# Optimization experiments

Measured on AMD Instinct MI355X. Metric: run time of the kernel, lower is better.

## Reference

```python
import math
import jax
import jax.numpy as jnp
from jax import lax

D_MODEL = 1024
BATCH = 1
SEQ = 16384
DEPTH = 4

GRID_W = 64
CTX_LEN = 256
N_BRANCH = 3
BRANCH_WIDTH = 512
EPS = 1e-6

LRU_WIDTH = 512
LRU_HEADS = 8
LRU_HEAD_DIM = LRU_WIDTH // LRU_HEADS
LRU_C = 8.0
CONV_W = 4
CONV_LEFT = 2
CONV_RIGHT = CONV_W - 1 - CONV_LEFT

RWKV_WIDTH = 512
RWKV_HEAD_DIM = 64
RWKV_HEADS = RWKV_WIDTH // RWKV_HEAD_DIM
DECAY_LORA = 64
ICLR_LORA = 64
GATE_LORA = 128
RWKV_IN = 3 * RWKV_WIDTH + 2 * DECAY_LORA + 2 * ICLR_LORA + GATE_LORA
RWKV_GN_EPS = 64e-5

S5_WIDTH = 512
S5_GROUP = 16
S5_GROUPS = S5_WIDTH // S5_GROUP
S5_STATE = 64

N_IN = 2 * LRU_WIDTH + RWKV_IN + S5_WIDTH + N_BRANCH * D_MODEL

FFN_HIDDEN = -(-8 * D_MODEL // (3 * 256)) * 256


def rms_norm(x, g):
    xf = x.astype(jnp.float32)
    y = xf * lax.rsqrt(jnp.mean(xf * xf, axis=-1, keepdims=True) + EPS)
    return (y * g.astype(jnp.float32)).astype(x.dtype)


def modulate(xn, shift, scale):
    return xn * (1.0 + scale) + shift


def to_col_major(t, rows):
    b, l, ch = t.shape
    return t.reshape(b, rows, GRID_W, ch).transpose(0, 2, 1, 3).reshape(b, l, ch)


def to_raster(t, rows):
    b, l, ch = t.shape
    return t.reshape(b, GRID_W, rows, ch).transpose(0, 2, 1, 3).reshape(b, l, ch)


def conv_centred(x, w, bias):
    l = x.shape[1]
    xp = jnp.pad(x, ((0, 0), (CONV_LEFT, CONV_RIGHT), (0, 0)))
    out = bias + w[0] * xp[:, 0:l]
    for j in range(1, CONV_W):
        out = out + w[j] * xp[:, j:j + l]
    return out


def _lin_combine(e1, e2):
    a1, b1 = e1
    a2, b2 = e2
    return a1 * a2, a2 * b1 + b2


def linear_scan(a, b, h0, reverse):
    j = -1 if reverse else 0
    b = b.at[:, j].add(a[:, j] * h0)
    _, h = lax.associative_scan(_lin_combine, (a, b), reverse=reverse, axis=1)
    return h, h[:, 0] if reverse else h[:, -1]


def _complex_combine(e1, e2):
    ar1, ai1, br1, bi1 = e1
    ar2, ai2, br2, bi2 = e2
    return (ar2 * ar1 - ai2 * ai1, ar2 * ai1 + ai2 * ar1,
            ar2 * br1 - ai2 * bi1 + br2, ar2 * bi1 + ai2 * br1 + bi2)


def complex_linear_scan(a_re, a_im, b_re, b_im, h0_re, h0_im, reverse):
    j = -1 if reverse else 0
    b_re = b_re.at[:, j].add(a_re[:, j] * h0_re - a_im[:, j] * h0_im)
    b_im = b_im.at[:, j].add(a_re[:, j] * h0_im + a_im[:, j] * h0_re)
    _, _, h_re, h_im = lax.associative_scan(_complex_combine, (a_re, a_im, b_re, b_im), reverse=reverse, axis=1)
    k = 0 if reverse else -1
    return h_re, h_im, h_re[:, k], h_im[:, k]


def rglru_direction(xc, w_a, b_a, w_x, b_x, lam, h0, reverse):
    b, l, _ = xc.shape
    xh = xc.reshape(b, l, LRU_HEADS, LRU_HEAD_DIM)
    gate_r = jax.nn.sigmoid(jnp.einsum('blhi,hij->blhj', xh, w_a).reshape(b, l, LRU_WIDTH) + b_a)
    gate_i = jax.nn.sigmoid(jnp.einsum('blhi,hij->blhj', xh, w_x).reshape(b, l, LRU_WIDTH) + b_x)
    log_a = -LRU_C * gate_r * jax.nn.softplus(-lam)
    a = jnp.exp(log_a)
    u = jnp.sqrt(-jnp.expm1(2.0 * log_a)) * (gate_i * xc)
    return linear_scan(a, u, h0, reverse)


def mixer_rglru(xa, ga, conv_w, conv_b, w_a, b_a, w_x, b_x, lam, h0):
    xc = conv_centred(xa, conv_w, conv_b)
    hs, fins = [], []
    for d in range(2):
        h, f = rglru_direction(xc, w_a[d], b_a[d], w_x[d], b_x[d], lam[d], h0[d], d == 1)
        hs.append(h)
        fins.append(f)
    return jax.nn.gelu(ga) * (hs[0] + hs[1]), jnp.stack(fins)


def token_shift(z, mu):
    zp = jnp.pad(z, ((0, 0), (1, 1), (0, 0)))
    return z + mu * (0.5 * (zp[:, :-2] + zp[:, 2:]) - z)


def wkv7_scan(r, w, k, v, kk, iclr, s0, reverse):
    def step(s, inp):
        r_t, w_t, k_t, v_t, kk_t, a_t = inp
        sa = jnp.einsum('bhvk,bhk->bhv', s, kk_t)
        s = (s * w_t[:, :, None, :] - sa[..., None] * (kk_t * a_t)[:, :, None, :]
             + v_t[..., None] * k_t[:, :, None, :])
        return s, jnp.einsum('bhvk,bhk->bhv', s, r_t)
    xs = tuple(jnp.moveaxis(t, 1, 0) for t in (r, w, k, v, kk, iclr))
    s_fin, y = lax.scan(step, s0, xs, reverse=reverse)
    return jnp.moveaxis(y, 0, 1), s_fin


def mixer_rwkv7(zb, mu, w0, w2, a0, a2, g2, k_k, k_a, r_k, ln_w, ln_b, s0):
    b, l, _ = zb.shape
    zb = token_shift(zb, mu)
    wdt = RWKV_WIDTH
    r, k, v, wd, ad, gd = jnp.split(
        zb, [wdt, 2 * wdt, 3 * wdt, 3 * wdt + 2 * DECAY_LORA, 3 * wdt + 2 * DECAY_LORA + 2 * ICLR_LORA], axis=-1)

    def heads(t):
        return t.reshape(b, l, RWKV_HEADS, RWKV_HEAD_DIM)

    kk = heads(k * k_k)
    kk = kk * lax.rsqrt(jnp.sum(kk * kk, axis=-1, keepdims=True) + 1e-12)
    r_h, v_h = heads(r), heads(v)
    wd = wd.reshape(b, l, 2, DECAY_LORA)
    ad = ad.reshape(b, l, 2, ICLR_LORA)
    ys, bonuses, fins = [], [], []
    for d in range(2):
        w_log = -jax.nn.softplus(-(w0[d] + jnp.tanh(wd[:, :, d]) @ w2[d])) - 0.5
        decay = jnp.exp(-jnp.exp(w_log))
        iclr = jax.nn.sigmoid(a0[d] + ad[:, :, d] @ a2[d])
        k_d = heads(k * (1.0 + (iclr - 1.0) * k_a))
        y_d, s_d = wkv7_scan(r_h, heads(decay), k_d, v_h, kk, heads(iclr), s0[d], d == 1)
        ys.append(y_d)
        bonuses.append(jnp.sum(r_h * k_d * r_k, axis=-1, keepdims=True) * v_h)
        fins.append(s_d)
    y = ys[0] + ys[1]
    mean = jnp.mean(y, axis=-1, keepdims=True)
    var = jnp.mean(jnp.square(y - mean), axis=-1, keepdims=True)
    y = ((y - mean) * lax.rsqrt(var + RWKV_GN_EPS)).reshape(b, l, wdt) * ln_w + ln_b
    y = y + (bonuses[0] + bonuses[1]).reshape(b, l, wdt)
    g = jax.nn.sigmoid(gd) @ g2
    return y * g, jnp.stack(fins)


def s5_direction(u, lam_re, lam_im, log_step, b_re, b_im, c_re, c_im, h0_re, h0_im, reverse):
    step = jnp.exp(log_step)[:, None]
    x_re, ang = lam_re * step, lam_im * step
    mag = jnp.exp(x_re)
    lb_re, lb_im = mag * jnp.cos(ang), mag * jnp.sin(ang)
    nr = jnp.expm1(x_re) * jnp.cos(ang) - 2.0 * jnp.square(jnp.sin(0.5 * ang))
    den = lam_re * lam_re + lam_im * lam_im
    f_re = (nr * lam_re + lb_im * lam_im) / den
    f_im = (lb_im * lam_re - nr * lam_im) / den
    bb_re = f_re[..., None] * b_re - f_im[..., None] * b_im
    bb_im = f_re[..., None] * b_im + f_im[..., None] * b_re
    bu_re = jnp.einsum('blgc,gpc->blgp', u, bb_re)
    bu_im = jnp.einsum('blgc,gpc->blgp', u, bb_im)
    a_re = jnp.broadcast_to(lb_re, bu_re.shape)
    a_im = jnp.broadcast_to(lb_im, bu_im.shape)
    h_re, h_im, fin_re, fin_im = complex_linear_scan(a_re, a_im, bu_re, bu_im, h0_re, h0_im, reverse)
    y = jnp.einsum('blgp,gcp->blgc', h_re, c_re) - jnp.einsum('blgp,gcp->blgc', h_im, c_im)
    return y, jnp.stack([fin_re, fin_im])


def mixer_s5(u, lam_re, lam_im, log_step, b_re, b_im, c_re, c_im, d_skip, w_glu, b_glu, h0):
    b, l, _ = u.shape
    ug = u.reshape(b, l, S5_GROUPS, S5_GROUP)
    ys, fins = [], []
    for d in range(2):
        y_d, f_d = s5_direction(ug, lam_re[d], lam_im[d], log_step[d], b_re[d], b_im[d],
                                c_re[d], c_im[d], h0[d, 0], h0[d, 1], d == 1)
        ys.append(y_d)
        fins.append(f_d)
    y = jax.nn.gelu((ys[0] + ys[1]).reshape(b, l, S5_WIDTH) + d_skip * u)
    return y * jax.nn.sigmoid(y @ w_glu + b_glu), jnp.stack(fins)


def token_mixers(z, lp, h_lru, s_rwkv, h_s5, rows):
    z = z.astype(jnp.float32)
    o1 = LRU_WIDTH
    o2 = 2 * LRU_WIDTH
    o3 = o2 + RWKV_IN
    o4 = o3 + S5_WIDTH
    xa, ga, zb, uc, zg = jnp.split(z, [o1, o2, o3, o4], axis=-1)
    y_a, fin_lru = mixer_rglru(xa, ga, lp['lru_conv_w'], lp['lru_conv_b'], lp['lru_wa'], lp['lru_ba'],
                               lp['lru_wx'], lp['lru_bx'], lp['lru_lam'], h_lru)
    y_b, fin_rwkv = mixer_rwkv7(zb, lp['rwkv_mu'], lp['rwkv_w0'], lp['rwkv_w2'], lp['rwkv_a0'], lp['rwkv_a2'],
                                lp['rwkv_g2'], lp['rwkv_kk'], lp['rwkv_ka'], lp['rwkv_rk'],
                                lp['rwkv_lnw'], lp['rwkv_lnb'], s_rwkv)
    if rows is not None:
        uc = to_col_major(uc, rows)
    y_c, fin_s5 = mixer_s5(uc, lp['s5_lam_re'], lp['s5_lam_im'], lp['s5_log_step'], lp['s5_b_re'],
                           lp['s5_b_im'], lp['s5_c_re'], lp['s5_c_im'], lp['s5_d'], lp['s5_w_glu'],
                           lp['s5_b_glu'], h_s5)
    if rows is not None:
        y_c = to_raster(y_c, rows)
    ys = jnp.stack([y_a, y_b, y_c], axis=2)
    return ys, zg, (fin_lru, fin_rwkv, fin_s5)


def merge_project(ys, zg, w_branch, w_out):
    b, l = ys.shape[:2]
    g = jax.nn.sigmoid(zg).reshape(b, l, N_BRANCH, D_MODEL)
    proj = jnp.einsum('blkw,kwd->blkd', ys, w_branch)
    return jnp.sum(g * proj, axis=2) @ w_out


def swiglu(xn, w_in, w_out):
    gate, up = jnp.split(xn @ w_in, 2, axis=-1)
    return (jax.nn.silu(gate) * up) @ w_out


# ... rest of the reference not shown
```

## Files before the change

kernel.hip:

```cpp
#define TID_MBCNT 1
#include <hip/hip_runtime.h>
#include <hip/hip_cooperative_groups.h>
#include <cstdio>
namespace cg = cooperative_groups;

#define LAS __attribute__((address_space(3)))
#define UNR _Pragma("unroll")
typedef unsigned short bf16_t;
typedef short bf16x8 __attribute__((ext_vector_type(8)));
typedef float f32x4 __attribute__((ext_vector_type(4)));
typedef unsigned u32x2 __attribute__((ext_vector_type(2)));
typedef unsigned u32x4 __attribute__((ext_vector_type(4)));

constexpr int TOK = 16640, NLAYER = 4;
#ifndef SINGLE_LAUNCH
#define SINGLE_LAUNCH 1
#endif
constexpr int NTHR = 512;
constexpr int LDS_STAGE = 131072;
constexpr int LDS_BYTES = LDS_STAGE + 16;

constexpr size_t SZ_TB512 = (size_t)TOK * 512 * 2;
constexpr size_t OFF_H = 0;
constexpr size_t OFF_HN = OFF_H + (size_t)TOK * 1024 * 4;
constexpr size_t OFF_W1 = OFF_HN + (size_t)TOK * 1024 * 2;
constexpr size_t W_INA = OFF_W1;
constexpr size_t W_LRU = W_INA + (size_t)3584 * 1024 * 2;
constexpr size_t W_LORA = W_LRU + (size_t)2048 * 512 * 2;
constexpr size_t W_S5Y = W_LORA + (size_t)2560 * 384 * 2;
constexpr size_t W_S5E = W_S5Y + (size_t)32 * 256 * 512 * 2;
constexpr size_t W_GLU = W_S5E + (size_t)32 * 256 * 256 * 2;
constexpr size_t OFF_YS = W_GLU + (size_t)512 * 512 * 2;
constexpr size_t OFF_ZB = OFF_YS + 3 * SZ_TB512;
constexpr size_t OFF_MISC = OFF_ZB + (size_t)TOK * 2048 * 2;
constexpr size_t M_MODV = OFF_MISC;
constexpr size_t M_PW = M_MODV + (size_t)4 * 2 * 6144 * 4;
constexpr size_t M_BB = M_PW + (size_t)4 * 2 * 32 * 64 * 17 * 2 * 4;
constexpr size_t M_CA = M_BB + (size_t)4 * 2 * 32 * 64 * 16 * 2 * 4;
constexpr size_t M_CB = M_CA + (size_t)2 * 260 * 512 * 4;
constexpr size_t M_HIN = M_CB + (size_t)2 * 260 * 512 * 4;
constexpr size_t M_KT = M_HIN + (size_t)2 * 260 * 512 * 4;
constexpr size_t M_BAR = OFF_MISC + 16777216 - 16384;
constexpr size_t OFF_X = OFF_MISC + 16777216;
constexpr size_t X_ZA = OFF_X;
constexpr size_t X_XC = X_ZA + (size_t)TOK * 1536 * 2;
constexpr size_t X_LA = X_XC + SZ_TB512;
constexpr size_t X_LU = X_LA + 2 * SZ_TB512;
constexpr size_t X_A5 = X_LU + 2 * SZ_TB512;
constexpr size_t X_LW = OFF_X;
constexpr size_t X_IC = X_LW + 2 * SZ_TB512;
constexpr size_t X_G = X_IC + 2 * SZ_TB512;
constexpr size_t X_YD1 = X_G + SZ_TB512;
constexpr size_t X_LORAA = X_YD1 + SZ_TB512;
constexpr size_t X_PQ = X_LORAA + (size_t)TOK * 384 * 2;
constexpr size_t X_SC = X_PQ + (size_t)16 * 64 * 8192 * 4;
constexpr size_t X_ZG = OFF_X;
constexpr size_t X_ACT = OFF_X;
constexpr size_t W_INZG = X_PQ;
constexpr size_t W_BR = W_INZG + (size_t)3072 * 1024 * 2;
constexpr size_t W_OUT = W_BR + (size_t)3 * 1024 * 512 * 2;
constexpr size_t W_FIN = W_OUT + (size_t)1024 * 1024 * 2;
constexpr size_t W_FOUT = W_FIN + (size_t)5632 * 1024 * 2;
constexpr size_t X_M = W_FOUT + (size_t)1024 * 2816 * 2;
constexpr size_t WS_END = X_M + (size_t)TOK * 1024 * 2 + 1048576;

struct Params { const float* in[42]; float* out; unsigned char* ws; };

enum { I_X = 0, I_C, I_CTX, I_CCTX, I_WMOD, I_BMOD, I_NORM1, I_NORM2, I_NORMF, I_WIN, I_CONVW, I_CONVB, I_WA, I_BA, I_WX, I_BX, I_LAM,
       I_MU, I_W0, I_W2, I_A0, I_A2, I_G2, I_KK, I_KA, I_RK, I_LNW, I_LNB, I_S5LRE, I_S5LIM, I_S5STEP, I_S5BRE, I_S5BIM, I_S5CRE, I_S5CIM,
       I_S5D, I_WGLU, I_BGLU, I_WBR, I_WOUT, I_WFIN, I_WFOUT };

__device__ __forceinline__ bf16_t f2bf(float f) { unsigned u = __float_as_uint(f); u += 0x7FFFu + ((u >> 16) & 1u); return (bf16_t)(u >> 16); }
__device__ __forceinline__ float bf2f(bf16_t b) { return __uint_as_float(((unsigned)b) << 16); }
typedef __bf16 bf16x2_t __attribute__((ext_vector_type(2)));
typedef float f32x2_t __attribute__((ext_vector_type(2)));
__device__ __forceinline__ unsigned pack2(float a, float b) { f32x2_t v = {a, b}; bf16x2_t r = __builtin_convertvector(v, bf16x2_t); return __builtin_bit_cast(unsigned, r); }
__device__ __forceinline__ void st4bf(bf16_t* p, float a, float b, float c, float d) { u32x2 w; w.x = pack2(a, b); w.y = pack2(c, d); *(u32x2*)p = w; }
__device__ __forceinline__ void ld4bf(const bf16_t* p, float (&o)[4]) { u32x2 w = *(const u32x2*)p; o[0] = __uint_as_float(w.x << 16); o[1] = __uint_as_float(w.x & 0xFFFF0000u); o[2] = __uint_as_float(w.y << 16); o[3] = __uint_as_float(w.y & 0xFFFF0000u); }
__device__ __forceinline__ void ld8bf(const bf16_t* p, float (&o)[8]) { const u32x4 w = *(const u32x4*)p;
    o[0] = __uint_as_float(w.x << 16); o[1] = __uint_as_float(w.x & 0xFFFF0000u); o[2] = __uint_as_float(w.y << 16); o[3] = __uint_as_float(w.y & 0xFFFF0000u);
    o[4] = __uint_as_float(w.z << 16); o[5] = __uint_as_float(w.z & 0xFFFF0000u); o[6] = __uint_as_float(w.w << 16); o[7] = __uint_as_float(w.w & 0xFFFF0000u); }
__device__ __forceinline__ void st8bf(bf16_t* p, const float (&v)[8]) { u32x4 w; w.x = pack2(v[0], v[1]); w.y = pack2(v[2], v[3]); w.z = pack2(v[4], v[5]); w.w = pack2(v[6], v[7]); *(u32x4*)p = w; }
#ifdef OLD_SIGM
__device__ __forceinline__ float sigm(float x) { return 1.0f / (1.0f + __expf(-x)); }
#else
__device__ __forceinline__ float sigm(float x) { return __builtin_amdgcn_rcpf(1.0f + __expf(-x)); }
#endif
__device__ __forceinline__ float softplusf(float x) { return x > 15.f ? x : __logf(1.0f + __expf(x)); }
__device__ __forceinline__ float gelu_t(float x) { float t = tanhf(0.7978845608028654f * (x + 0.044715f * x * x * x)); return 0.5f * x * (1.0f + t); }
__device__ __forceinline__ float silu(float x) { return x * sigm(x); }
__device__ __forceinline__ int tok_of(int dir, int p) { return dir == 0 ? p : (p < 256 ? 255 - p : 16895 - p); }
__device__ __forceinline__ int s5_tok(int p) { if (p < 256) return p; int q = p - 256; return 256 + (q & 255) * 64 + (q >> 8); }
__device__ __forceinline__ float shx(float v, int o, int lane) { return __int_as_float(__builtin_amdgcn_ds_bpermute((lane ^ o) << 2, __float_as_int(v))); }
__device__ __forceinline__ float wave_sum(float v, int lane) {
#pragma unroll
    for (int o = 32; o >= 1; o >>= 1) v += shx(v, o, lane);
    return v;
}
__device__ __forceinline__ float zshift(const bf16_t* ZB, int tk, int col, float mu) {
    const int lo = tk < 256 ? 0 : 256, hi = tk < 256 ? 256 : TOK;
    const float z = bf2f(ZB[(size_t)tk * 2048 + col]);
    const float zp = (tk - 1 >= lo) ? bf2f(ZB[(size_t)(tk - 1) * 2048 + col]) : 0.f;
    const float zn = (tk + 1 < hi) ? bf2f(ZB[(size_t)(tk + 1) * 2048 + col]) : 0.f;
    return z + mu * (0.5f * (zp + zn) - z);
}

constexpr int BM = 256, BK = 64, HALF = 128, HTB = HALF * BK * 2, NXCD = 8, WGM = 8;
__device__ __forceinline__ int lds_byte(int r, int c) { const int st = (r >> 4) * 2 + (c >> 5), rr = r & 15, cc = c & 31, ob = rr * 64 + cc * 2; return st * 1024 + (ob ^ (((ob >> 9) & 1) << 5)); }
__device__ __forceinline__ void stage_rc(int b, int& R, int& C) { const int st = b / 1024, sb = b % 1024, swz = sb ^ (((sb >> 9) & 1) << 5); R = (st >> 1) * 16 + swz / 64; C = (st & 1) * 32 + (swz % 64) / 2; }

struct Unit { int pm, pn, g; };
struct GemmArgs { const bf16_t* A; const bf16_t* Bt; int lda, ldb, K; };

struct StaticOrder {
    int nM, nN, nwg, G, c;
    __device__ void init(int M, int N, int bid_l) { nM = M / BM; nN = N / BM; nwg = nM * nN; G = gridDim.x; c = bid_l; }
    __device__ bool next(int i, Unit& u) const {
// ... 234 lines not shown
            EPI_BN { const int col = EPI_COL(bj, n); const f32x4 v = acc[ai][bj][m][n];
                float* hp = H + (size_t)row * 1024 + col; f32x4 hv = *(f32x4*)hp; const f32x4 gg = *(const f32x4*)(gv + col);
                hv += gg * v; *(f32x4*)hp = hv; } }
    }
};
struct EpiFfn {
    bf16_t* ACT; int row0;
    __device__ __forceinline__ void operator()(const AccT& acc, const Unit& u, int wr, int wc, int fr, int fq) const {
        EPI_ROWS { const int row = row0 + EPI_ROW;
            EPI_B { const int g32 = (u.pn * 256 + bj * 128 + wc * 32) >> 5, oc = g32 * 16 + 4 * fq;
                const f32x4 g = acc[ai][bj][m][0], up = acc[ai][bj][m][1];
                st4bf(ACT + (size_t)row * 2816 + oc, silu(g[0]) * up[0], silu(g[1]) * up[1], silu(g[2]) * up[2], silu(g[3]) * up[3]); } }
    }
};

template <class Map>
__device__ __forceinline__ void conv_T(const float* src, int src_ld, bf16_t* dst, int Nd, int K, Map map, float* sm, int shift, int tid_l, int bid_l) {
    const int tk = K / 64, ntile = (Nd / 64) * tk;
    for (int t = (bid_l + shift) % gridDim.x; t < ntile; t += gridDim.x) {
        const int n0 = (t / tk) * 64, k0 = (t % tk) * 64;
        { const int n = tid_l & 63, kq = tid_l >> 6; const int col = map(n0 + n);
            for (int e = 0; e < 8; ++e) { const int k = e * 8 + kq; sm[k * 65 + n] = col >= 0 ? src[(size_t)(k0 + k) * src_ld + col] : 0.f; } }
        __syncthreads();
        { const int k = tid_l & 63, nq = tid_l >> 6;
            for (int e = 0; e < 8; ++e) { const int n2 = e * 8 + nq; dst[(size_t)(n0 + n2) * K + k0 + k] = f2bf(sm[k * 65 + n2]); } }
        __syncthreads();
    }
}
struct MapIna { __device__ int operator()(int n) const { return n < 1024 ? n : (n < 1536 ? 2944 + (n - 1024) : (n < 3456 ? 1024 + (n - 1536) : -1)); } };
struct MapOff { int off; __device__ int operator()(int n) const { return off + n; } };
struct MapFfn { __device__ int operator()(int n) const { const int g32 = n >> 5, w = n & 31; return w < 16 ? g32 * 16 + w : 2816 + g32 * 16 + (w - 16); } };

__device__ __forceinline__ void norm_rows(const float* H, const float* nw, const float* modl, const float* modc, int shoff, int scoff, bf16_t* HN, int row_begin, int tid_l, int bid_l) {
    const int wid = tid_l >> 6, lane = tid_l & 63;
    for (int row = row_begin + bid_l * 8 + wid; row < TOK; row += gridDim.x * 8) {
        const float* hp = H + (size_t)row * 1024; const float* mv = row < 256 ? modc : modl;
        f32x4 x[4]; float ss = 0.f;
        UNR for (int e = 0; e < 4; ++e) { x[e] = *(const f32x4*)(hp + e * 256 + lane * 4); ss += x[e][0] * x[e][0] + x[e][1] * x[e][1] + x[e][2] * x[e][2] + x[e][3] * x[e][3]; }
        ss = wave_sum(ss, lane); const float sc = rsqrtf(ss * (1.0f / 1024.0f) + 1e-6f);
        UNR for (int e = 0; e < 4; ++e) { const int c = e * 256 + lane * 4; float y[4];
            UNR for (int j = 0; j < 4; ++j) y[j] = x[e][j] * sc * nw[c + j] * (1.0f + mv[scoff + c + j]) + mv[shoff + c + j];
            st4bf(HN + (size_t)row * 1024 + c, y[0], y[1], y[2], y[3]); }
    }
}

typedef float f32x2 __attribute__((ext_vector_type(2)));
__device__ __forceinline__ float quad_sum(float v) {
    v += __int_as_float(__builtin_amdgcn_mov_dpp(__float_as_int(v), 0xB1, 0xF, 0xF, true));
    v += __int_as_float(__builtin_amdgcn_mov_dpp(__float_as_int(v), 0x4E, 0xF, 0xF, true));
    return v;
}
constexpr int WCH = 260, WNC = 64, WSC = 13, WVEC = 6 * 64;
template <int R, bool WITH_Y>
__device__ __forceinline__ void wkv_steps(f32x2 (&s)[R][8], const float* stg, float* sy, int nst, int row0, bool hasv, int sub) {
    for (int jj = 0; jj < nst; ++jj) {
        const float* base = stg + jj * WVEC + sub * 16;
        f32x2 kk[8];
#pragma unroll
        for (int i = 0; i < 4; ++i) { const f32x4 t = *(const f32x4*)(base + 64 + i * 4); kk[2 * i] = (f32x2){t[0], t[1]}; kk[2 * i + 1] = (f32x2){t[2], t[3]}; }
        float nsa[R], vv[R];
#pragma unroll
        for (int r = 0; r < R; ++r) { f32x2 a = s[r][0] * kk[0];
#pragma unroll
            for (int i = 1; i < 8; ++i) a = __builtin_elementwise_fma(s[r][i], kk[i], a);
            nsa[r] = -quad_sum(a[0] + a[1]); vv[r] = hasv ? stg[jj * WVEC + 320 + row0 + r] : 0.f; }
        f32x2 w[8], bb[8], kd[8];
#pragma unroll
        for (int i = 0; i < 4; ++i) { const f32x4 t0 = *(const f32x4*)(base + i * 4), t1 = *(const f32x4*)(base + 128 + i * 4), t2 = *(const f32x4*)(base + 192 + i * 4);
            w[2 * i] = (f32x2){t0[0], t0[1]}; w[2 * i + 1] = (f32x2){t0[2], t0[3]}; bb[2 * i] = (f32x2){t1[0], t1[1]}; bb[2 * i + 1] = (f32x2){t1[2], t1[3]};
            kd[2 * i] = (f32x2){t2[0], t2[1]}; kd[2 * i + 1] = (f32x2){t2[2], t2[3]}; }
#pragma unroll
        for (int r = 0; r < R; ++r) { const f32x2 v2 = (f32x2){vv[r], vv[r]}, n2 = (f32x2){nsa[r], nsa[r]};
#pragma unroll
            for (int i = 0; i < 8; ++i) { const f32x2 t = __builtin_elementwise_fma(n2, bb[i], v2 * kd[i]); s[r][i] = __builtin_elementwise_fma(s[r][i], w[i], t); } }
        if (WITH_Y) {
            f32x2 rr[8];
#pragma unroll
            for (int i = 0; i < 4; ++i) { const f32x4 t = *(const f32x4*)(base + 256 + i * 4); rr[2 * i] = (f32x2){t[0], t[1]}; rr[2 * i + 1] = (f32x2){t[2], t[3]}; }
#pragma unroll
            for (int r = 0; r < R; ++r) { f32x2 a = s[r][0] * rr[0];
#pragma unroll
                for (int i = 1; i < 8; ++i) a = __builtin_elementwise_fma(s[r][i], rr[i], a);
                const float y = quad_sum(a[0] + a[1]); if (sub == 0) sy[jj * 64 + row0 + r] = y; }
        }
    }
}
__device__ __forceinline__ void wkv_stage_all(float* smem, const bf16_t* ZBp, const bf16_t* LWp, const bf16_t* ICp, float mur, float muk, float muv, float kkwv, float kawv,
                                              int dir, int head, int c0, int sc, int wd, int ln) {
    const int col = head * 64 + ln;
    float zr[7][3], zk[7][3], zv[7][3], lwv[7], icv[7];
#pragma unroll
    for (int it = 0; it < 7; ++it) { const int pr = wd + it * 8;
        if (pr < 4 * WSC) { const int qq = pr / WSC, jj = pr % WSC, tk = tok_of(dir, (c0 + qq) * WCH + sc * WSC + jj);
            const int lo = tk < 256 ? 0 : 256, hi = tk < 256 ? 256 : TOK; const bool hp = tk - 1 >= lo, hn = tk + 1 < hi;
            const bf16_t* z0 = ZBp + (size_t)tk * 2048 + col;
            zr[it][1] = bf2f(z0[0]); zk[it][1] = bf2f(z0[512]); zv[it][1] = bf2f(z0[1024]);
            zr[it][0] = hp ? bf2f(z0[-2048]) : 0.f; zk[it][0] = hp ? bf2f(z0[-2048 + 512]) : 0.f; zv[it][0] = hp ? bf2f(z0[-2048 + 1024]) : 0.f;
            zr[it][2] = hn ? bf2f(z0[2048]) : 0.f; zk[it][2] = hn ? bf2f(z0[2048 + 512]) : 0.f; zv[it][2] = hn ? bf2f(z0[2048 + 1024]) : 0.f;
            const size_t o = ((size_t)dir * TOK + tk) * 512 + col; lwv[it] = bf2f(LWp[o]); icv[it] = bf2f(ICp[o]); } }
#pragma unroll
    for (int it = 0; it < 7; ++it) { const int pr = wd + it * 8;
        if (pr < 4 * WSC) { float* dst = smem + pr * WVEC;
            const float r = zr[it][1] + mur * (0.5f * (zr[it][0] + zr[it][2]) - zr[it][1]);
            const float k = zk[it][1] + muk * (0.5f * (zk[it][0] + zk[it][2]) - zk[it][1]);
            const float v = zv[it][1] + muv * (0.5f * (zv[it][0] + zv[it][2]) - zv[it][1]);
            const float kx = k * kkwv; const float ssq = wave_sum(kx * kx, ln); const float kk = kx * rsqrtf(ssq + 1e-12f);
            const float w = __expf(lwv[it]), ic = icv[it];
            dst[ln] = w; dst[64 + ln] = kk; dst[128 + ln] = kk * ic; dst[192 + ln] = k * (1.0f + (ic - 1.0f) * kawv); dst[256 + ln] = r; dst[320 + ln] = v; } }
}

__device__ __forceinline__ int launder_s(int i) { asm volatile("" : "+s"(i)); return i; }
#define IN(i) (p.in[launder_s(i)])
constexpr int PH_PER_LAYER = 19;
constexpr int NPHASE = 1 + NLAYER * PH_PER_LAYER + 1;

#define ZA ((bf16_t*)(ws + X_ZA))
#define ZB ((bf16_t*)(ws + OFF_ZB))
#define XC ((bf16_t*)(ws + X_XC))
#define LA ((bf16_t*)(ws + X_LA))
#define LU ((bf16_t*)(ws + X_LU))
#define A5 ((bf16_t*)(ws + X_A5))
#define YS ((bf16_t*)(ws + OFF_YS))
#define YA YS
#define YB (YS + (size_t)TOK * 512)
#define YC (YS + (size_t)2 * TOK * 512)
#define S5E ((float*)(ws + OFF_HN))
#define CA ((float*)(ws + M_CA))
#define CB ((float*)(ws + M_CB))
#define HIN ((float*)(ws + M_HIN))
#define LW ((bf16_t*)(ws + X_LW))
#define IC ((bf16_t*)(ws + X_IC))
#define GG ((bf16_t*)(ws + X_G))
#define YD1 ((bf16_t*)(ws + X_YD1))
#define LORAA ((bf16_t*)(ws + X_LORAA))
#define PQ ((float*)(ws + X_PQ))
#define SCS ((float*)(ws + X_SC))
#define ZG ((bf16_t*)(ws + X_ZG))
#define ACT ((bf16_t*)(ws + X_ACT))
#define MM ((bf16_t*)(ws + X_M))
template <int KSEL>
__device__ __forceinline__ void run_phase(const Params& p, int ph, unsigned char* shm, int wv) {
    unsigned char* ws = p.ws;
    float* sm = (float*)shm;
    LAS unsigned char* lds = (LAS unsigned char*)shm;
#ifdef TID_MBCNT
    int tid; asm volatile("v_mbcnt_lo_u32_b32 %0, -1, 0\n\tv_mbcnt_hi_u32_b32 %0, -1, %0" : "=v"(tid)); tid += wv * 64;
#else
    int tid = threadIdx.x; asm volatile("" : "+v"(tid)); (void)wv;
#endif
    int bid = blockIdx.x; asm volatile("" : "+s"(bid));
#define wid (tid >> 6)
#define lane (tid & 63)
#define gtid ((size_t)bid * NTHR + tid)
#define gthreads ((size_t)gridDim.x * NTHR)
    float* H = (float*)(ws + OFF_H);
    bf16_t* HN = (bf16_t*)(ws + OFF_HN);
    float* MODV = (float*)(ws + M_MODV);
    float* PW = (float*)(ws + M_PW);
    float* BBT = (float*)(ws + M_BB);

    if (KSEL == 100 && ph != 0) return;
    if (KSEL == 101 && ph != NPHASE - 1) return;
    if (KSEL >= 0 && KSEL < 100 && (ph == 0 || ph == NPHASE - 1)) return;
    if (ph == 0) {
        for (int vb = bid; vb < 48 + 32 + 512; vb += gridDim.x) {
            if (vb < 48) {
                __syncthreads();
                for (int k = tid; k < 1024; k += NTHR) { sm[k] = silu(IN(I_C)[k]); sm[1024 + k] = silu(IN(I_CCTX)[k]); }
                __syncthreads();
                const int idx = vb * NTHR + tid, layer = idx / 6144, n = idx % 6144;
                const float* w = IN(I_WMOD) + (size_t)layer * 1024 * 6144 + n;
                float al = 0.f, ac = 0.f;
                for (int k = 0; k < 1024; ++k) { const float wv = w[(size_t)k * 6144]; al += sm[k] * wv; ac += sm[1024 + k] * wv; }
                const float b = IN(I_BMOD)[layer * 6144 + n];
                MODV[(layer * 2 + 0) * 6144 + n] = al + b; MODV[(layer * 2 + 1) * 6144 + n] = ac + b;
            } else if (vb < 80) {
                const int idx = (vb - 48) * NTHR + tid;
                const int pp = idx & 63, g = (idx >> 6) & 31, ld = idx >> 11;
                const float lre = IN(I_S5LRE)[idx], lim = IN(I_S5LIM)[idx], step = __expf(IN(I_S5STEP)[ld * 32 + g]);
                const float xr = lre * step, ang = lim * step;
                for (int t = 0; t <= 16; ++t) { const float mg = expf(xr * t); PW[((size_t)idx * 17 + t) * 2] = mg * cosf(ang * t); PW[((size_t)idx * 17 + t) * 2 + 1] = mg * sinf(ang * t); }
                const float mg = expf(xr), lbim = mg * sinf(ang), sh = sinf(0.5f * ang);
                const float nr = expm1f(xr) * cosf(ang) - 2.0f * sh * sh, den = lre * lre + lim * lim;
                const float fre = (nr * lre + lbim * lim) / den, fim = (lbim * lre - nr * lim) / den;
                for (int c = 0; c < 16; ++c) { const float br = IN(I_S5BRE)[(size_t)idx * 16 + c], bi = IN(I_S5BIM)[(size_t)idx * 16 + c];
                    BBT[((size_t)idx * 16 + c) * 2] = fre * br - fim * bi; BBT[((size_t)idx * 16 + c) * 2 + 1] = fre * bi + fim * br; }
                (void)pp;
            } else {
                const int cb = vb - 80;
// ... 138 lines not shown
                    UNR for (int j = 0; j < 13; ++j) { const int q = q0 + j, sx = dir == 0 ? q : (q < 16 ? 15 - q : 1055 - q);
                        *(unsigned*)(A5 + ((size_t)g * 1040 + sx) * 512 + 256 + cb) = pack2(hr, hi);
                        const float nr = ar * hr - ai * hi + er[j], ni = ar * hi + ai * hr + ei[j]; hr = nr; hi = ni; } }
                __syncthreads();
            }
        }
    } break;
    case 5: {
        if (bid < 2) { const int dir = bid, ch = tid; float h = 0.f;
            for (int c0 = 0; c0 < 260; c0 += 13) { float a[13], b[13];
                UNR for (int j = 0; j < 13; ++j) { a[j] = CA[(dir * 260 + c0 + j) * 512 + ch]; b[j] = CB[(dir * 260 + c0 + j) * 512 + ch]; }
                UNR for (int j = 0; j < 13; ++j) { HIN[(dir * 260 + c0 + j) * 512 + ch] = h; h = __expf(a[j]) * h + b[j]; } } }
        __syncthreads(); asm volatile("" : "+v"(tid));
        { GemmArgs g{A5, (const bf16_t*)(ws + W_S5Y), 512, 512, 512}; S5Order S; S.init(254, bid);
          gemm_phase(lds, g, S, EpiS5Y{ZA, XC, IN(I_S5D) + L * 512}, tid); }
    } break;
    case 6: {
        for (int ct = bid; ct < 260; ct += gridDim.x) { const int ch = tid;
            float h = HIN[(0 * 260 + ct) * 512 + ch];
            for (int j0 = 0; j0 < 64; j0 += 16) { float la[16], uu[16];
                UNR for (int j = 0; j < 16; ++j) { const size_t o = (size_t)(ct * 64 + j0 + j) * 512 + ch; la[j] = bf2f(LA[o]); uu[j] = bf2f(LU[o]); }
                UNR for (int j = 0; j < 16; ++j) { const size_t o = (size_t)(ct * 64 + j0 + j) * 512 + ch; h = __expf(la[j]) * h + uu[j]; YA[o] = f2bf(h); } }
            const int c1 = ct < 4 ? 3 - ct : 263 - ct; h = HIN[(1 * 260 + c1) * 512 + ch];
            for (int j0 = 0; j0 < 64; j0 += 16) { float la[16], uu[16], ga[16], hf[16];
                UNR for (int j = 0; j < 16; ++j) { const int tk = ct * 64 + 63 - j0 - j; const size_t o = (size_t)tk * 512 + ch, o1 = (size_t)TOK * 512 + o;
                    la[j] = bf2f(LA[o1]); uu[j] = bf2f(LU[o1]); ga[j] = bf2f(ZA[(size_t)tk * 1536 + 512 + ch]); hf[j] = bf2f(YA[o]); }
                UNR for (int j = 0; j < 16; ++j) { const int tk = ct * 64 + 63 - j0 - j; const size_t o = (size_t)tk * 512 + ch;
                    h = __expf(la[j]) * h + uu[j]; YA[o] = f2bf(gelu_t(ga[j]) * (hf[j] + h)); } } }
        __syncthreads(); asm volatile("" : "+v"(tid));
        { GemmArgs g{XC, (const bf16_t*)(ws + W_GLU), 512, 512, 512}; StaticOrder S; S.init(TOK, 512, bid);
          gemm_phase(lds, g, S, EpiGlu{XC, YC, IN(I_BGLU) + L * 512}, tid); }
    } break;
    case 7: {
        const float* mu = IN(I_MU) + L * 1920;
        for (size_t i = gtid; i < (size_t)TOK * 48; i += gthreads) { const int tk = (int)(i / 48), q = (int)(i % 48) * 8;
            const int lo = tk < 256 ? 0 : 256, hi = tk < 256 ? 256 : TOK; const bf16_t* zp = ZB + (size_t)tk * 2048 + 1536 + q;
            float z[8], zp1[8], zn1[8], o[8];
            ld8bf(zp, z);
            if (tk - 1 >= lo) ld8bf(zp - 2048, zp1); else { UNR for (int e = 0; e < 8; ++e) zp1[e] = 0.f; }
            if (tk + 1 < hi) ld8bf(zp + 2048, zn1); else { UNR for (int e = 0; e < 8; ++e) zn1[e] = 0.f; }
            UNR for (int e = 0; e < 8; ++e) { const float zz = z[e] + mu[1536 + q + e] * (0.5f * (zp1[e] + zn1[e]) - z[e]); o[e] = q < 128 ? tanhf(zz) : (q < 256 ? zz : sigm(zz)); }
            st8bf(LORAA + (size_t)tk * 384 + q, o); }
    } break;
    case 8: {
        GemmArgs g{LORAA, (const bf16_t*)(ws + W_LORA), 384, 384, 384}; StaticOrder S; S.init(TOK, 2560, bid);
        gemm_phase(lds, g, S, EpiLora{LW, IC, GG, IN(I_W0) + L * 1024, IN(I_A0) + L * 1024}, tid);
    } break;
    case 9: {
        const float* mu = IN(I_MU) + L * 1920; const float* kkw = IN(I_KK) + L * 512; const float* kaw = IN(I_KA) + L * 512;
        for (int t4 = bid; t4 < 16 * WNC / 4; t4 += gridDim.x) {
            const int q = wid >> 1, half = wid & 1, task = t4 * 4 + q, hd = task / WNC, c = task % WNC;
            const int sub = tid & 3, row0 = ((tid & 63) >> 2) * 4;
            const int pcol = (hd & 7) * 64 + lane; const float mur = mu[pcol], muk = mu[512 + pcol], muv = mu[1024 + pcol], kkwv = kkw[pcol], kawv = kaw[pcol];
            f32x2 s[4][8];
            UNR for (int r = 0; r < 4; ++r) UNR for (int i = 0; i < 8; ++i) { const int ch = sub * 16 + 2 * i;
                s[r][i] = (f32x2){(half == 1 && row0 + r == ch) ? 1.f : 0.f, (half == 1 && row0 + r == ch + 1) ? 1.f : 0.f}; }
            for (int sc = 0; sc < WCH / WSC; ++sc) {
                __syncthreads();
                wkv_stage_all(sm, ZB, LW, IC, mur, muk, muv, kkwv, kawv, hd >> 3, hd & 7, (t4 * 4) % WNC, sc, wid, lane);
                __syncthreads();
                wkv_steps<4, false>(s, sm + q * WSC * WVEC, nullptr, WSC, row0, half == 0, sub);
            }
            UNR for (int r = 0; r < 4; ++r) { float* dst = PQ + ((size_t)hd * WNC + c) * 8192 + half * 4096 + (row0 + r) * 64 + sub * 16;
                UNR for (int i = 0; i < 8; i += 2) *(f32x4*)(dst + 2 * i) = (f32x4){s[r][i][0], s[r][i][1], s[r][i + 1][0], s[r][i + 1][1]}; }
        }
    } break;
    case 10: {
        for (int task = bid; task < 128; task += gridDim.x) { const int hd = task >> 3, rg = task & 7, r = tid >> 6, i = tid & 63, vrow = rg * 8 + r;
            float sv = 0.f; float* Ps = sm + 512;
            const float* P0 = PQ + ((size_t)hd * WNC) * 8192;
            f32x4 pa = *(const f32x4*)(P0 + 4096 + tid * 8), pb = *(const f32x4*)(P0 + 4096 + tid * 8 + 4); float qc = P0[vrow * 64 + i];
            for (int c = 0; c < WNC; ++c) {
                __syncthreads();
                *(f32x4*)(Ps + tid * 8) = pa; *(f32x4*)(Ps + tid * 8 + 4) = pb; sm[r * 64 + i] = sv;
                SCS[((size_t)hd * WNC + c) * 4096 + vrow * 64 + i] = sv;
                float a2 = qc;
                if (c + 1 < WNC) { const float* P1 = PQ + ((size_t)hd * WNC + c + 1) * 8192; pa = *(const f32x4*)(P1 + 4096 + tid * 8); pb = *(const f32x4*)(P1 + 4096 + tid * 8 + 4); qc = P1[vrow * 64 + i]; }
                __syncthreads();
#pragma unroll 16
                for (int a = 0; a < 64; ++a) a2 += sm[r * 64 + a] * Ps[a * 64 + i];
                sv = a2;
            }
            __syncthreads();
        }
    } break;
    case 11: {
        const float* mu = IN(I_MU) + L * 1920; const float* kkw = IN(I_KK) + L * 512; const float* kaw = IN(I_KA) + L * 512;
        for (int t4 = bid; t4 < 16 * WNC / 4; t4 += gridDim.x) {
            const int q = wid >> 1, task = t4 * 4 + q, hd = task / WNC, c = task % WNC;
            const int sub = tid & 3, row0 = ((tid & 127) >> 2) * 2;
            const int pcol = (hd & 7) * 64 + lane; const float mur = mu[pcol], muk = mu[512 + pcol], muv = mu[1024 + pcol], kkwv = kkw[pcol], kawv = kaw[pcol];
            f32x2 s[2][8]; float* sy = sm + 4 * WSC * WVEC;
            UNR for (int r = 0; r < 2; ++r) { const float* src = SCS + ((size_t)hd * WNC + c) * 4096 + (row0 + r) * 64 + sub * 16;
                UNR for (int i = 0; i < 8; i += 2) { const f32x4 t = *(const f32x4*)(src + 2 * i); s[r][i] = (f32x2){t[0], t[1]}; s[r][i + 1] = (f32x2){t[2], t[3]}; } }
            for (int sc = 0; sc < WCH / WSC; ++sc) {
                __syncthreads();
                wkv_stage_all(sm, ZB, LW, IC, mur, muk, muv, kkwv, kawv, hd >> 3, hd & 7, (t4 * 4) % WNC, sc, wid, lane);
                __syncthreads();
                wkv_steps<2, true>(s, sm + q * WSC * WVEC, sy + q * WSC * 64, WSC, row0, true, sub);
                __syncthreads();
                for (int e = tid; e < 4 * WSC * 64; e += NTHR) { const int qq = e / (WSC * 64), jj = (e / 64) % WSC, vch = e & 63, tk2 = t4 * 4 + qq, hd2 = tk2 / WNC, c2 = tk2 % WNC, d2 = hd2 >> 3;
                    bf16_t* YD = d2 == 0 ? YB : YD1; YD[(size_t)tok_of(d2, c2 * WCH + sc * WSC + jj) * 512 + (hd2 & 7) * 64 + vch] = f2bf(sy[e]); }
            }
        }
    } break;
    case 12: {
        const float* mu = IN(I_MU) + L * 1920; const float* kaw = IN(I_KA) + L * 512; const float* rk = IN(I_RK) + L * 512;
        const float* lnw = IN(I_LNW) + L * 512; const float* lnb = IN(I_LNB) + L * 512;
        for (int wt0 = (bid * 8 + wid) * 4; wt0 < TOK * 8; wt0 += gridDim.x * 8 * 4) {
            float yv[4], rz[4][3], kz[4][3], vz[4][3], i0[4], i1[4], gv[4];
            UNR for (int u = 0; u < 4; ++u) { const int wt = wt0 + u, tk = wt >> 3, col = (wt & 7) * 64 + lane; const size_t o = (size_t)tk * 512 + col;
                const int lo = tk < 256 ? 0 : 256, hi = tk < 256 ? 256 : TOK; const bool hp = tk - 1 >= lo, hn = tk + 1 < hi; const bf16_t* z0 = ZB + (size_t)tk * 2048 + col;
                yv[u] = bf2f(YB[o]) + bf2f(YD1[o]); i0[u] = bf2f(IC[o]); i1[u] = bf2f(IC[(size_t)TOK * 512 + o]); gv[u] = bf2f(GG[o]);
                rz[u][1] = bf2f(z0[0]); kz[u][1] = bf2f(z0[512]); vz[u][1] = bf2f(z0[1024]);
                rz[u][0] = hp ? bf2f(z0[-2048]) : 0.f; kz[u][0] = hp ? bf2f(z0[-2048 + 512]) : 0.f; vz[u][0] = hp ? bf2f(z0[-2048 + 1024]) : 0.f;
                rz[u][2] = hn ? bf2f(z0[2048]) : 0.f; kz[u][2] = hn ? bf2f(z0[2048 + 512]) : 0.f; vz[u][2] = hn ? bf2f(z0[2048 + 1024]) : 0.f; }
            UNR for (int u = 0; u < 4; ++u) { const int wt = wt0 + u, tk = wt >> 3, col = (wt & 7) * 64 + lane; const size_t o = (size_t)tk * 512 + col;
                const float y = yv[u];
                const float mean = wave_sum(y, lane) * (1.0f / 64.0f); const float dv = y - mean; const float var = wave_sum(dv * dv, lane) * (1.0f / 64.0f);
                float yn = dv * rsqrtf(var + 64e-5f) * lnw[col] + lnb[col];
                const float r = rz[u][1] + mu[col] * (0.5f * (rz[u][0] + rz[u][2]) - rz[u][1]);
                const float kx = kz[u][1] + mu[512 + col] * (0.5f * (kz[u][0] + kz[u][2]) - kz[u][1]);
                const float v = vz[u][1] + mu[1024 + col] * (0.5f * (vz[u][0] + vz[u][2]) - vz[u][1]);
                const float kd0 = kx * (1.0f + (i0[u] - 1.0f) * kaw[col]), kd1 = kx * (1.0f + (i1[u] - 1.0f) * kaw[col]);
                const float bon = wave_sum(r * (kd0 + kd1) * rk[col], lane);
                yn += bon * v;
                YB[o] = f2bf(yn * gv[u]); } }
        __syncthreads();
        conv_T(IN(I_WIN) + (size_t)L * 1024 * 6528, 6528, (bf16_t*)(ws + W_INZG), 3072, 1024, MapOff{3456}, sm, 0, tid, bid);
        for (int kb = 0; kb < 3; ++kb) conv_T(IN(I_WBR) + ((size_t)L * 3 + kb) * 512 * 1024, 1024, (bf16_t*)(ws + W_BR) + (size_t)kb * 1024 * 512, 1024, 512, MapOff{0}, sm, kb * 64, tid, bid);
        conv_T(IN(I_WOUT) + (size_t)L * 1024 * 1024, 1024, (bf16_t*)(ws + W_OUT), 1024, 1024, MapOff{0}, sm, 192, tid, bid);
        conv_T(IN(I_WFIN) + (size_t)L * 1024 * 5632, 5632, (bf16_t*)(ws + W_FIN), 5632, 1024, MapFfn(), sm, 0, tid, bid);
        conv_T(IN(I_WFOUT) + (size_t)L * 2816 * 1024, 1024, (bf16_t*)(ws + W_FOUT), 1024, 2816, MapOff{0}, sm, 128, tid, bid);
        norm_rows(H, IN(I_NORM1) + L * 1024, modl, modc, 0, 1024, HN, row0, tid, bid);
    } break;
    case 13: {
        GemmArgs g{HN + (size_t)row0 * 1024, (const bf16_t*)(ws + W_INZG), 1024, 1024, 1024}; StaticOrder S; S.init(Mrows, 3072, bid);
        gemm_phase(lds, g, S, EpiZg{ZG, row0}, tid);
    } break;
    case 14: {
        GemmArgs g{YS + (size_t)row0 * 512, (const bf16_t*)(ws + W_BR), 512, 512, 512}; TripleOrder S; S.init(Mrows, bid);
        gemm_phase(lds, g, S, EpiMerge1{ZG, MM, row0}, tid);
    } break;
    case 15: {
        GemmArgs g{MM + (size_t)row0 * 1024, (const bf16_t*)(ws + W_OUT), 1024, 1024, 1024}; StaticOrder S; S.init(Mrows, 1024, bid);
        gemm_phase(lds, g, S, EpiRes{H, modl + 2048, modc + 2048, row0}, tid);
    } break;
    case 16: {
        norm_rows(H, IN(I_NORM2) + L * 1024, modl, modc, 3072, 4096, HN, row0, tid, bid);
    } break;
    case 17: {
        GemmArgs g{HN + (size_t)row0 * 1024, (const bf16_t*)(ws + W_FIN), 1024, 1024, 1024}; StaticOrder S; S.init(Mrows, 5632, bid);
        gemm_phase(lds, g, S, EpiFfn{ACT, row0}, tid);
    } break;
    case 18: {
        GemmArgs g{ACT + (size_t)row0 * 2816, (const bf16_t*)(ws + W_FOUT), 2816, 2816, 2816}; StaticOrder S; S.init(Mrows, 1024, bid);
// ... 170 lines not shown
```

Measured before the change: 10.28 ms.

## Replace WKV second-pass rescan with linear correction via propagated read vectors

The chunked WKV scan's first pass now also computes, for each token, the local zero-state output and the read vector r transformed by the chunk's transition from its start (stored in bf16 in a new RT buffer). The second pass no longer re-stages inputs and re-runs the recurrence from the carried-in state. It adds the carried-in state times the stored vector to the local output with a dense 64-wide dot product per token. This removes the sequential second scan at the cost of extra first-pass work, extra workspace and more global traffic. It also adds bf16 rounding on the intermediate outputs.

```diff
diff --git a/kernel.hip b/kernel.hip
--- a/kernel.hip
+++ b/kernel.hip
@@ -62,7 +62,8 @@
 constexpr size_t W_FIN = W_OUT + (size_t)1024 * 1024 * 2;
 constexpr size_t W_FOUT = W_FIN + (size_t)5632 * 1024 * 2;
 constexpr size_t X_M = W_FOUT + (size_t)1024 * 2816 * 2;
-constexpr size_t WS_END = X_M + (size_t)TOK * 1024 * 2 + 1048576;
+constexpr size_t X_RT = X_SC + (size_t)16 * 64 * 4096 * 4;
+constexpr size_t WS_END = X_RT + 2 * SZ_TB512 + 1048576;
 
 struct Params { const float* in[42]; float* out; unsigned char* ws; };
 
@@ -403,7 +404,7 @@
 }
 constexpr int WCH = 260, WNC = 64, WSC = 13, WVEC = 6 * 64;
 template <int R, bool WITH_Y>
-__device__ __forceinline__ void wkv_steps(f32x2 (&s)[R][8], const float* stg, float* sy, int nst, int row0, bool hasv, int sub) {
+__device__ __forceinline__ void wkv_steps(f32x2 (&s)[R][8], const float* stg, float* sy, int sys, int nst, int row0, bool hasv, int sub) {
     for (int jj = 0; jj < nst; ++jj) {
         const float* base = stg + jj * WVEC + sub * 16;
         f32x2 kk[8];
@@ -432,7 +433,7 @@
             for (int r = 0; r < R; ++r) { f32x2 a = s[r][0] * rr[0];
 #pragma unroll
                 for (int i = 1; i < 8; ++i) a = __builtin_elementwise_fma(s[r][i], rr[i], a);
-                const float y = quad_sum(a[0] + a[1]); if (sub == 0) sy[jj * 64 + row0 + r] = y; }
+                const float y = quad_sum(a[0] + a[1]); if (sub == 0) sy[jj * sys + row0 + r] = y; }
         }
     }
 }
@@ -486,6 +487,7 @@
 #define LORAA ((bf16_t*)(ws + X_LORAA))
 #define PQ ((float*)(ws + X_PQ))
 #define SCS ((float*)(ws + X_SC))
+#define RT ((bf16_t*)(ws + X_RT))
 #define ZG ((bf16_t*)(ws + X_ZG))
 #define ACT ((bf16_t*)(ws + X_ACT))
 #define MM ((bf16_t*)(ws + X_M))
@@ -730,14 +732,18 @@
             const int q = wid >> 1, half = wid & 1, task = t4 * 4 + q, hd = task / WNC, c = task % WNC;
             const int sub = tid & 3, row0 = ((tid & 63) >> 2) * 4;
             const int pcol = (hd & 7) * 64 + lane; const float mur = mu[pcol], muk = mu[512 + pcol], muv = mu[1024 + pcol], kkwv = kkw[pcol], kawv = kaw[pcol];
-            f32x2 s[4][8];
+            f32x2 s[4][8]; float* sy = sm + 4 * WSC * WVEC;
             UNR for (int r = 0; r < 4; ++r) UNR for (int i = 0; i < 8; ++i) { const int ch = sub * 16 + 2 * i;
                 s[r][i] = (f32x2){(half == 1 && row0 + r == ch) ? 1.f : 0.f, (half == 1 && row0 + r == ch + 1) ? 1.f : 0.f}; }
             for (int sc = 0; sc < WCH / WSC; ++sc) {
                 __syncthreads();
                 wkv_stage_all(sm, ZB, LW, IC, mur, muk, muv, kkwv, kawv, hd >> 3, hd & 7, (t4 * 4) % WNC, sc, wid, lane);
                 __syncthreads();
-                wkv_steps<4, false>(s, sm + q * WSC * WVEC, nullptr, WSC, row0, half == 0, sub);
+                wkv_steps<4, true>(s, sm + q * WSC * WVEC, sy + q * WSC * 128 + half * 64, 128, WSC, row0, half == 0, sub);
+                __syncthreads();
+                { const int dir = hd >> 3, head = hd & 7; bf16_t* YD = dir == 0 ? YB : YD1;
+                  for (int e = tid; e < 4 * WSC * 128; e += NTHR) { const int qq = e / (WSC * 128), jj = (e >> 7) % WSC, rw = e & 127, tk = tok_of(dir, ((t4 * 4) % WNC + qq) * WCH + sc * WSC + jj);
+                      if (rw < 64) YD[(size_t)tk * 512 + head * 64 + rw] = f2bf(sy[e]); else RT[((size_t)dir * TOK + tk) * 512 + head * 64 + (rw - 64)] = f2bf(sy[e]); } }
             }
             UNR for (int r = 0; r < 4; ++r) { float* dst = PQ + ((size_t)hd * WNC + c) * 8192 + half * 4096 + (row0 + r) * 64 + sub * 16;
                 UNR for (int i = 0; i < 8; i += 2) *(f32x4*)(dst + 2 * i) = (f32x4){s[r][i][0], s[r][i][1], s[r][i + 1][0], s[r][i + 1][1]}; }
@@ -763,23 +769,19 @@
         }
     } break;
     case 11: {
-        const float* mu = IN(I_MU) + L * 1920; const float* kkw = IN(I_KK) + L * 512; const float* kaw = IN(I_KA) + L * 512;
-        for (int t4 = bid; t4 < 16 * WNC / 4; t4 += gridDim.x) {
-            const int q = wid >> 1, task = t4 * 4 + q, hd = task / WNC, c = task % WNC;
-            const int sub = tid & 3, row0 = ((tid & 127) >> 2) * 2;
-            const int pcol = (hd & 7) * 64 + lane; const float mur = mu[pcol], muk = mu[512 + pcol], muv = mu[1024 + pcol], kkwv = kkw[pcol], kawv = kaw[pcol];
-            f32x2 s[2][8]; float* sy = sm + 4 * WSC * WVEC;
-            UNR for (int r = 0; r < 2; ++r) { const float* src = SCS + ((size_t)hd * WNC + c) * 4096 + (row0 + r) * 64 + sub * 16;
-                UNR for (int i = 0; i < 8; i += 2) { const f32x4 t = *(const f32x4*)(src + 2 * i); s[r][i] = (f32x2){t[0], t[1]}; s[r][i + 1] = (f32x2){t[2], t[3]}; } }
-            for (int sc = 0; sc < WCH / WSC; ++sc) {
-                __syncthreads();
-                wkv_stage_all(sm, ZB, LW, IC, mur, muk, muv, kkwv, kawv, hd >> 3, hd & 7, (t4 * 4) % WNC, sc, wid, lane);
-                __syncthreads();
-                wkv_steps<2, true>(s, sm + q * WSC * WVEC, sy + q * WSC * 64, WSC, row0, true, sub);
-                __syncthreads();
-                for (int e = tid; e < 4 * WSC * 64; e += NTHR) { const int qq = e / (WSC * 64), jj = (e / 64) % WSC, vch = e & 63, tk2 = t4 * 4 + qq, hd2 = tk2 / WNC, c2 = tk2 % WNC, d2 = hd2 >> 3;
-                    bf16_t* YD = d2 == 0 ? YB : YD1; YD[(size_t)tok_of(d2, c2 * WCH + sc * WSC + jj) * 512 + (hd2 & 7) * 64 + vch] = f2bf(sy[e]); }
-            }
+        for (int task = bid; task < 16 * WNC; task += gridDim.x) { const int hd = task / WNC, c = task % WNC, dir = hd >> 3, head = hd & 7;
+            float sc_[64];
+            { const float* src = SCS + ((size_t)hd * WNC + c) * 4096 + lane * 64; UNR for (int i = 0; i < 64; i += 4) { const f32x4 t = *(const f32x4*)(src + i); sc_[i] = t[0]; sc_[i + 1] = t[1]; sc_[i + 2] = t[2]; sc_[i + 3] = t[3]; } }
+            __syncthreads();
+            for (int e = tid; e < WCH * 8; e += NTHR) { const int t = e >> 3, i8 = (e & 7) * 8; float v8[8];
+                ld8bf(RT + ((size_t)dir * TOK + tok_of(dir, c * WCH + t)) * 512 + head * 64 + i8, v8);
+                *(f32x4*)(sm + t * 64 + i8) = (f32x4){v8[0], v8[1], v8[2], v8[3]}; *(f32x4*)(sm + t * 64 + i8 + 4) = (f32x4){v8[4], v8[5], v8[6], v8[7]}; }
+            __syncthreads();
+            bf16_t* YD = dir == 0 ? YB : YD1;
+            for (int t = wid; t < WCH; t += 8) { const size_t o = (size_t)tok_of(dir, c * WCH + t) * 512 + head * 64 + lane;
+                float a0 = bf2f(YD[o]), a1 = 0.f, a2 = 0.f, a3 = 0.f; const float* rt = sm + t * 64;
+                UNR for (int i = 0; i < 64; i += 4) { const f32x4 r4 = *(const f32x4*)(rt + i); a0 = fmaf(sc_[i], r4[0], a0); a1 = fmaf(sc_[i + 1], r4[1], a1); a2 = fmaf(sc_[i + 2], r4[2], a2); a3 = fmaf(sc_[i + 3], r4[3], a3); }
+                YD[o] = f2bf((a0 + a1) + (a2 + a3)); }
         }
     } break;
     case 12: {
```

After: 9.425 ms. -8.3%, faster.
